# Optimization experiments

Hardware: AMD Instinct MI355X
Metric: run time of the kernel (lower is better)

## Reference

```python
import jax, jax.numpy as jnp
from jax import lax

D_MODEL = 1024
BATCH = 8
SEQ = 4096
DEPTH = 2

HEAD_DIM = 64
MIX_HEADS = D_MODEL // HEAD_DIM
A_HEADS = MIX_HEADS // 2
B_HEADS = MIX_HEADS - A_HEADS
C_HEADS = MIX_HEADS
C_KV_HEADS = max(1, C_HEADS // 8)
A_WIDTH = A_HEADS * HEAD_DIM
B_WIDTH = B_HEADS * HEAD_DIM
C_WIDTH = C_HEADS * HEAD_DIM
C_KV_WIDTH = C_KV_HEADS * HEAD_DIM
EVEN_IN = 4 * A_WIDTH + 4 * B_WIDTH
ODD_IN = 2 * C_WIDTH + 2 * C_KV_WIDTH
DILATED_PAIRS = ((128, 1), (512, 4), (2048, 16))
MOBA_BLOCK = 256
MOBA_TOPK = 3
MOBA_QCHUNK = 32
C_WINDOW = 128
BAND_BLOCK = 128
ROPE_THETA = 10000.0
NORM_EPS = 1e-6
NEG_INF = -1e30
N_EVEN = (DEPTH + 1) // 2
N_ODD = DEPTH // 2


def rms_norm(x, g):
    xf = x.astype(jnp.float32)
    xf = xf * lax.rsqrt(jnp.mean(xf * xf, axis=-1, keepdims=True) + NORM_EPS)
    return xf.astype(x.dtype) * g


def rope_tables(seq):
    pos = jnp.arange(seq, dtype=jnp.float32)
    inv_freq = ROPE_THETA ** (-jnp.arange(0, HEAD_DIM, 2, dtype=jnp.float32) / HEAD_DIM)
    ang = pos[:, None] * inv_freq[None, :]
    ang = jnp.concatenate([ang, ang], axis=-1)
    return jnp.cos(ang), jnp.sin(ang)


def apply_rope(t, cos, sin):
    tf = t.astype(jnp.float32)
    t1, t2 = jnp.split(tf, 2, axis=-1)
    rot = jnp.concatenate([-t2, t1], axis=-1)
    return (tf * cos + rot * sin).astype(t.dtype)


def qk_prep(t, g, cos, sin):
    return apply_rope(rms_norm(t, g), cos, sin)


def to_heads(t, n_heads):
    b, s, _ = t.shape
    return t.reshape(b, s, n_heads, HEAD_DIM).transpose(0, 2, 1, 3)


def from_heads(t):
    b, h, s, d = t.shape
    return t.transpose(0, 2, 1, 3).reshape(b, s, h * d)


def split_cols(t, widths):
    parts, start = [], 0
    for w in widths:
        parts.append(t[..., start:start + w])
        start += w
    return parts


def banded_attention(q, k, v, max_dist, sinks=None):
    n, hk, g, seq, d = q.shape
    nq = -(-seq // BAND_BLOCK)
    lp = nq * BAND_BLOCK
    qb = jnp.pad(q, ((0, 0), (0, 0), (0, 0), (0, lp - seq), (0, 0))).reshape(n, hk, g, nq, BAND_BLOCK, d)
    kv_pad = ((0, 0), (0, 0), (BAND_BLOCK, lp - seq), (0, 0))

    def windows(t):
        tb = jnp.pad(t, kv_pad).reshape(n, hk, nq + 1, BAND_BLOCK, d)
        return jnp.concatenate([tb[:, :, :-1], tb[:, :, 1:]], axis=3)

    kw, vw = windows(k), windows(v)
    s = jnp.einsum('nhgcqd,nhckd->nhgcqk', qb, kw, preferred_element_type=jnp.float32) * (d ** -0.5)
    blk = jnp.arange(nq)[:, None, None]
    qi = jnp.arange(BAND_BLOCK)[None, :, None]
    kj = jnp.arange(2 * BAND_BLOCK)[None, None, :]
    dist = BAND_BLOCK + qi - kj
    kpos = (blk - 1) * BAND_BLOCK + kj
    mask = (dist >= 0) & (dist <= max_dist) & (kpos >= 0)
    s = jnp.where(mask, s, NEG_INF)
    m = jnp.max(s, axis=-1)
    if sinks is not None:
        sk = sinks.astype(jnp.float32)[None, :, :, None, None]
        m = jnp.maximum(m, sk)
    p = jnp.exp(s - m[..., None])
    l = jnp.sum(p, axis=-1)
    if sinks is not None:
        l = l + jnp.exp(sk - m)
    o = jnp.einsum('nhgcqk,nhckd->nhgcqd', p, vw.astype(jnp.float32)) / l[..., None]
    lse = m + jnp.log(l)
    o = o.reshape(n, hk, g, lp, d)[:, :, :, :seq]
    lse = lse.reshape(n, hk, g, lp)[:, :, :, :seq]
    return o, lse


def dilated_mixture_attention(q, k, v):
    b, h, seq, d = q.shape
    outs, lses = [], []
    for window, dil in DILATED_PAIRS:
        sub = seq // dil

        def to_sub(t):
            return t.reshape(b, h, sub, dil, d).transpose(0, 3, 1, 2, 4).reshape(b * dil, h, sub, d)

        o, lse = banded_attention(to_sub(q)[:, :, None], to_sub(k), to_sub(v), window // dil)
        outs.append(o[:, :, 0].reshape(b, dil, h, sub, d).transpose(0, 2, 3, 1, 4).reshape(b, h, seq, d))
        lses.append(lse[:, :, 0].reshape(b, dil, h, sub).transpose(0, 2, 3, 1).reshape(b, h, seq))
    w = jax.nn.softmax(jnp.stack(lses, axis=0), axis=0)
    return jnp.sum(w[..., None] * jnp.stack(outs, axis=0), axis=0)


def moba_attention(q, k, v):
    b, h, seq, d = q.shape
    nb = -(-seq // MOBA_BLOCK)
    sp = nb * MOBA_BLOCK
    pad = ((0, 0), (0, 0), (0, sp - seq), (0, 0))
    qp, kp, vp = jnp.pad(q, pad), jnp.pad(k, pad), jnp.pad(v, pad)
    kb = kp.reshape(b, h, nb, MOBA_BLOCK, d)
    vb = vp.reshape(b, h, nb, MOBA_BLOCK, d)
    scale = d ** -0.5
    own_blk = jnp.arange(sp) // MOBA_BLOCK
    n_sel = min(MOBA_TOPK, nb - 1)
    nc = sp // MOBA_QCHUNK

    def to_chunks(t):
        return jnp.moveaxis(t.reshape(b, h, nc, MOBA_QCHUNK, t.shape[-1]), 2, 0)

    xs = [jnp.arange(nc), to_chunks(qp)]
    if n_sel > 0:
        kmean = jnp.mean(kb.astype(jnp.float32), axis=3)
        gate = jnp.einsum('bhsd,bhnd->bhsn', qp.astype(jnp.float32), kmean)
        past = jnp.arange(nb)[None, :] < own_blk[:, None]
        gate = jnp.where(past, gate, NEG_INF)
        _, sel = lax.top_k(gate, n_sel)
        sel_valid = sel < own_blk[:, None]
        xs += [to_chunks(sel), to_chunks(sel_valid)]
    bi = jnp.arange(b)[:, None, None]
    hi = jnp.arange(h)[None, :, None]
    offs = jnp.arange(MOBA_BLOCK)

    def one_chunk(args):
        c, qc = args[0], args[1]
        qpos = c * MOBA_QCHUNK + jnp.arange(MOBA_QCHUNK)
        blk = (c * MOBA_QCHUNK) // MOBA_BLOCK
        k_own = lax.dynamic_slice_in_dim(kp, blk * MOBA_BLOCK, MOBA_BLOCK, axis=2)
        v_own = lax.dynamic_slice_in_dim(vp, blk * MOBA_BLOCK, MOBA_BLOCK, axis=2)
        s_own = jnp.einsum('bhqd,bhkd->bhqk', qc, k_own, preferred_element_type=jnp.float32) * scale
        causal = (blk * MOBA_BLOCK + offs)[None, :] <= qpos[:, None]
        s_own = jnp.where(causal, s_own, NEG_INF)
        if n_sel == 0:
            p = jax.nn.softmax(s_own, axis=-1)
            return jnp.einsum('bhqk,bhkd->bhqd', p, v_own.astype(jnp.float32))
        selc, validc = args[2], args[3]
        flat = selc.reshape(b, h, MOBA_QCHUNK * n_sel)
        k_sel = kb[bi, hi, flat].reshape(b, h, MOBA_QCHUNK, n_sel * MOBA_BLOCK, d)
        v_sel = vb[bi, hi, flat].reshape(b, h, MOBA_QCHUNK, n_sel * MOBA_BLOCK, d)
        s_sel = jnp.einsum('bhqd,bhqkd->bhqk', qc, k_sel, preferred_element_type=jnp.float32) * scale
        s_sel = jnp.where(jnp.repeat(validc, MOBA_BLOCK, axis=-1), s_sel, NEG_INF)
        p = jax.nn.softmax(jnp.concatenate([s_sel, s_own], axis=-1), axis=-1)
        nsk = n_sel * MOBA_BLOCK
        return (jnp.einsum('bhqk,bhqkd->bhqd', p[..., :nsk], v_sel.astype(jnp.float32))
                + jnp.einsum('bhqk,bhkd->bhqd', p[..., nsk:], v_own.astype(jnp.float32)))

    out = lax.map(one_chunk, tuple(xs))
    return jnp.moveaxis(out, 0, 2).reshape(b, h, sp, d)[:, :, :seq]


def sliding_window_sink_attention(q, k, v, sinks):
    b, hq, seq, d = q.shape
    g = hq // C_KV_HEADS
    o, _ = banded_attention(q.reshape(b, C_KV_HEADS, g, seq, d), k, v, C_WINDOW - 1,
                            sinks.reshape(C_KV_HEADS, g))
    return o.reshape(b, hq, seq, d)


def even_layer(x, g_norm, w_in, w_out, qn_a, kn_a, qn_b, kn_b, cos, sin):
    h = rms_norm(x, g_norm)
    proj = h @ w_in
    qa, ka, va, za, qb, kb, vb, zb = split_cols(proj, [A_WIDTH] * 4 + [B_WIDTH] * 4)
    qa = qk_prep(to_heads(qa, A_HEADS), qn_a, cos, sin)
    ka = qk_prep(to_heads(ka, A_HEADS), kn_a, cos, sin)
    qb = qk_prep(to_heads(qb, B_HEADS), qn_b, cos, sin)
    kb = qk_prep(to_heads(kb, B_HEADS), kn_b, cos, sin)
    oa = dilated_mixture_attention(qa, ka, to_heads(va, A_HEADS))
    ob = moba_attention(qb, kb, to_heads(vb, B_HEADS))
    y = from_heads(jnp.concatenate([oa, ob], axis=1)).astype(x.dtype)
    z = jnp.concatenate([za, zb], axis=-1)
    return x + (y * jax.nn.silu(z)) @ w_out


def odd_layer(x, g_norm, w_in, w_out, qn_c, kn_c, sinks, cos, sin):
    h = rms_norm(x, g_norm)
    proj = h @ w_in
    qc, kc, vc, zc = split_cols(proj, [C_WIDTH, C_KV_WIDTH, C_KV_WIDTH, C_WIDTH])
    qc = qk_prep(to_heads(qc, C_HEADS), qn_c, cos, sin)
    kc = qk_prep(to_heads(kc, C_KV_HEADS), kn_c, cos, sin)
    oc = sliding_window_sink_attention(qc, kc, to_heads(vc, C_KV_HEADS), sinks)
    y = from_heads(oc).astype(x.dtype)
    return x + (y * jax.nn.silu(zc)) @ w_out


def setup_inputs(seed: int = 0) -> dict:
    key = jax.random.key(seed)
    ks = jax.random.split(key, 16)

    def normal(k, shape, scale):
        return jax.random.normal(k, shape, jnp.float32) * scale

    def gain(k, shape):
        return 1.0 + 0.05 * jax.random.normal(k, shape, jnp.float32)

    return {
        'x': normal(ks[0], (BATCH, SEQ, D_MODEL), 1.0),
        'norm_even': gain(ks[1], (N_EVEN, D_MODEL)),
        'w_in_even': normal(ks[2], (N_EVEN, D_MODEL, EVEN_IN), D_MODEL ** -0.5),
        'w_out_even': normal(ks[3], (N_EVEN, A_WIDTH + B_WIDTH, D_MODEL), (A_WIDTH + B_WIDTH) ** -0.5),
        'qnorm_a': gain(ks[4], (N_EVEN, HEAD_DIM)),
        'knorm_a': gain(ks[5], (N_EVEN, HEAD_DIM)),
        'qnorm_b': gain(ks[6], (N_EVEN, HEAD_DIM)),
        'knorm_b': gain(ks[7], (N_EVEN, HEAD_DIM)),
        'norm_odd': gain(ks[8], (N_ODD, D_MODEL)),
        'w_in_odd': normal(ks[9], (N_ODD, D_MODEL, ODD_IN), D_MODEL ** -0.5),
        'w_out_odd': normal(ks[10], (N_ODD, C_WIDTH, D_MODEL), C_WIDTH ** -0.5),
        'qnorm_c': gain(ks[11], (N_ODD, HEAD_DIM)),
        'knorm_c': gain(ks[12], (N_ODD, HEAD_DIM)),
        'sinks_c': normal(ks[13], (N_ODD, C_HEADS), 1.0),
    }


def reference(x, norm_even, w_in_even, w_out_even, qnorm_a, knorm_a, qnorm_b, knorm_b,
              norm_odd, w_in_odd, w_out_odd, qnorm_c, knorm_c, sinks_c):
    cos, sin = rope_tables(x.shape[1])
    for layer in range(DEPTH):
        i = layer // 2
        if layer % 2 == 0:
            x = even_layer(x, norm_even[i], w_in_even[i], w_out_even[i],
                           qnorm_a[i], knorm_a[i], qnorm_b[i], knorm_b[i], cos, sin)
        else:
            x = odd_layer(x, norm_odd[i], w_in_odd[i], w_out_odd[i],
                          qnorm_c[i], knorm_c[i], sinks_c[i], cos, sin)
    return x
```

## Files before the change

kernel.hip:

```cpp
#include <hip/hip_runtime.h>
#include <hip/hip_cooperative_groups.h>
#include <cstdio>
#include <cstdint>
namespace cg = cooperative_groups;
namespace pg8 {
#define PG8_LAS __attribute__((address_space(3)))
typedef unsigned short bf16_t;
typedef short bf16x8 __attribute__((ext_vector_type(8)));
typedef float f32x4 __attribute__((ext_vector_type(4)));
typedef unsigned u32x4 __attribute__((ext_vector_type(4)));
constexpr int BM = 256, BK = 64, HALF = 128, HTB = HALF * BK * 2  , STAGE_BYTES = 8 * HTB, NXCD = 8, WGM = 8;

__host__ __device__ __forceinline__ int lds_byte(int r, int c) { const int st = (r >> 4) * 2 + (c >> 5), rr = r & 15, cc = c & 31, ob = rr * 64 + cc * 2; return st * 1024 + (ob ^ (((ob >> 9) & 1) << 5)); }
__host__ __device__ __forceinline__ void stage_rc(int b, int& R, int& C) { const int st = b / 1024, sb = b % 1024, swz = sb ^ (((sb >> 9) & 1) << 5); R = (st >> 1) * 16 + swz / 64; C = (st & 1) * 32 + (swz % 64) / 2; }
__host__ __device__ __forceinline__ int perm32(int rho) { const int n = rho >> 4, i = rho & 15; return 8 * (i >> 2) + 4 * n + (i & 3); }

struct Unit { int pm, pn; };
struct Gemm { const bf16_t* A; const bf16_t* Bt; int M, N, K; };

struct StaticOrder {
    int nM, nN, nwg, G, c;
    __host__ __device__ void init(int M, int N, int G_, int c_) { nM = M / BM; nN = N / BM; nwg = nM * nN; G = G_; c = c_; }
    __host__ __device__ bool next(int i, Unit& u) const {
        const long L = (long)i * G + c; if (L >= nwg) return false;
// ... 81 lines not shown
            PG8_WAIT_L(8); PG8_BAR; PG8_WAIT_L(0); PG8_MMA(0, 0, At, B0); PG8_BAR; PG8_SCHED;
            PG8_LDB(B1, 0, 1); PG8_STAGE(PG8_SB(0, 0), b2, voffB);
            PG8_BAR; PG8_WAIT_L(0); PG8_MMA(0, 1, At, B1); PG8_BAR;
            PG8_LDA(At, 0, 1); PG8_STAGE(PG8_SA(0, 0), a2, voffA);
            PG8_BAR; PG8_WAIT_L(0); PG8_MMA(1, 0, At, B0); PG8_BAR; PG8_SCHED;
            PG8_STAGE(PG8_SB(0, 1), b2 + hstep, voffB);
            PG8_WAIT_V(6); PG8_BAR; PG8_MMA(1, 1, At, B1); PG8_BAR;
            PG8_LDB(B0, 1, 0); PG8_SCHED; PG8_LDA(At, 1, 0); PG8_STAGE(PG8_SA(0, 1), a2 + hstep, voffA);
            PG8_WAIT_L(8); PG8_BAR; PG8_WAIT_L(0); PG8_MMA(0, 0, At, B0); PG8_BAR; PG8_SCHED;
            PG8_LDB(B1, 1, 1); PG8_STAGE(PG8_SB(1, 0), b3, voffB);
            PG8_BAR; PG8_WAIT_L(0); PG8_MMA(0, 1, At, B1); PG8_BAR;
            PG8_LDA(At, 1, 1); PG8_STAGE(PG8_SA(1, 0), a3, voffA);
            PG8_BAR; PG8_WAIT_L(0); PG8_MMA(1, 0, At, B0); PG8_BAR; PG8_SCHED;
            PG8_STAGE(PG8_SB(1, 1), b3 + hstep, voffB);
            PG8_WAIT_V(6); PG8_BAR; PG8_MMA(1, 1, At, B1); PG8_BAR;
            }
        }
        if constexpr (ALIGN_EPI) { if (wr == 0) PG8_BAR; }
        if constexpr (!Epi::AFTER_DRAIN) { E(acc, cur, wr, wc, fr, fq); S.done(cur); }
        if (!has_next) break;
#pragma unroll
        for (int a = 0; a < 2; ++a)
#pragma unroll
            for (int b = 0; b < 2; ++b)
#pragma unroll
                for (int m = 0; m < 4; ++m)
#pragma unroll
                    for (int n = 0; n < 2; ++n) acc[a][b][m][n] = (f32x4){0.f, 0.f, 0.f, 0.f};
        cur = nxt; cA = nA; cB = nB; ++ui;
        if constexpr (ALIGN_EPI) { if (wr == 1) PG8_BAR; }
    }
    PG8_WAIT_V(0);
    if constexpr (!ALIGN_EPI) { if (wr == 0) PG8_BAR; }
    PG8_BAR;
    if constexpr (Epi::AFTER_DRAIN) { E.fused(acc, cur, wr, wc, fr, fq, lds, wid, lane); S.done(cur); }
#undef PG8_SA
#undef PG8_SB
#undef PG8_STAGE
#undef PG8_LDA
#undef PG8_LDB
#undef PG8_MMA
#undef PG8_WAIT_V
#undef PG8_WAIT_L
#undef PG8_BAR
#undef PG8_SCHED
}
}

using pg8::bf16_t; using pg8::bf16x8; using pg8::f32x4; using pg8::u32x4; using pg8::Unit;
typedef float f32x16 __attribute__((ext_vector_type(16)));
typedef short s16x4 __attribute__((ext_vector_type(4)));
typedef unsigned u32x2 __attribute__((ext_vector_type(2)));
typedef float f32x2 __attribute__((ext_vector_type(2)));
#define DI __device__ __forceinline__
#define LAS __attribute__((address_space(3)))

constexpr int BATCH = 8, SEQ = 4096, DM = 1024, NTOK = BATCH * SEQ;
constexpr int N_IN0 = 4096, N_IN1 = 2304;
constexpr float NORM_EPS = 1e-6f;
constexpr float SC_LOG2 = 0.125f * 1.44269504088896341f;
constexpr float NEGBIG = -1e30f;
constexpr int NTHREADS = 512;
#ifndef PH_MASK
#define PH_MASK 0x7f
#endif
#ifndef PROBE_REP
#define PROBE_REP 0
#endif
#define NREP(k) (((PROBE_REP >> (k)) & 1) ? 2 : 1)
constexpr int LDS_BYTES = 131072 + 8192;

constexpr size_t MiB = 1u << 20;
constexpr size_t WS_BT0 = 0 * MiB, WS_BT1 = 8 * MiB, WS_BT2 = 10 * MiB, WS_BT3 = 15 * MiB;
constexpr size_t WS_BAR = 17 * MiB + 512 * 1024;
constexpr size_t WS_GAINS = 17 * MiB;
constexpr size_t WS_RSTD0 = 18 * MiB, WS_CS = 19 * MiB, WS_KMP = 20 * MiB, WS_SSQ = 21 * MiB;
constexpr size_t WS_XB = 32 * MiB;
constexpr size_t WS_Y = 32 * MiB;
constexpr size_t WS_QA = 96 * MiB, WS_KA = 128 * MiB, WS_VTA = 160 * MiB, WS_QB = 192 * MiB, WS_KB = 224 * MiB, WS_VTB = 256 * MiB;
constexpr size_t WS_ZS = 288 * MiB;
constexpr size_t WS_X1 = 352 * MiB;
constexpr size_t WS_X1B = 96 * MiB;
constexpr size_t WS_QC = 160 * MiB, WS_KC = 224 * MiB, WS_VTC = 232 * MiB, WS_ZS1 = 240 * MiB;
constexpr size_t WS_END = 480 * MiB;

struct Params {
    const float* x; const float* norm_even; const float* w_in_even; const float* w_out_even;
    const float* qn_a; const float* kn_a; const float* qn_b; const float* kn_b;
    const float* norm_odd; const float* w_in_odd; const float* w_out_odd; const float* qn_c; const float* kn_c; const float* sinks;
    float* out; unsigned char* ws;
};

typedef __bf16 bf16v2 __attribute__((ext_vector_type(2)));
DI unsigned cvt_pk(float lo, float hi) { const f32x2 v = {lo, hi}; return __builtin_bit_cast(unsigned, __builtin_convertvector(v, bf16v2)); }
DI float bf_lo(unsigned u) { return __uint_as_float(u << 16); }
DI float bf_hi(unsigned u) { return __uint_as_float(u & 0xffff0000u); }

DI void p0_weight_tile(LAS float* tile, const float* W, bf16_t* Bt, int N, const float* g, bool permute, int t) {
    const int tid = threadIdx.x;
    const int ntn = N / 64, k0 = (t / ntn) * 64, n0 = (t % ntn) * 64;
    {
        const int n = tid & 63, kr = tid >> 6;
#pragma unroll
        for (int i = 0; i < 8; ++i) { const int k = kr + 8 * i; tile[k * 65 + n] = W[(size_t)(k0 + k) * N + n0 + n] * (g ? g[k0 + k] : 1.0f); }
    }
    __syncthreads();
    {
        const int nn = tid >> 3, ks = tid & 7;
        const int nlog = n0 + nn;
        const int c = permute ? ((nlog & ~255) | (((nlog >> 5) & 1) << 7) | (((nlog >> 6) & 3) << 5) | (nlog & 31)) : nlog;
        float v[8];
#pragma unroll
        for (int i = 0; i < 8; ++i) v[i] = tile[(ks * 8 + i) * 65 + nn];
        u32x4 w; w.x = cvt_pk(v[0], v[1]); w.y = cvt_pk(v[2], v[3]); w.z = cvt_pk(v[4], v[5]); w.w = cvt_pk(v[6], v[7]);
        *(u32x4*)(Bt + (size_t)c * 1024 + k0 + ks * 8) = w;
    }
    __syncthreads();
}

DI void sincos_d(double x, double& s, double& c) {
    const double kq = __builtin_rint(x * 0.63661977236758134308);
    double r = __builtin_fma(-kq, 1.57079632679489655800e+00, x); r = __builtin_fma(-kq, 6.12323399573676603587e-17, r);
    const int q = ((int)kq) & 3;
    const double r2 = r * r;
    const double sp = r * (1.0 + r2 * (-1.0 / 6 + r2 * (1.0 / 120 + r2 * (-1.0 / 5040 + r2 * (1.0 / 362880 + r2 * (-1.0 / 39916800 + r2 * (1.0 / 6227020800.0)))))));
    const double cp = 1.0 + r2 * (-0.5 + r2 * (1.0 / 24 + r2 * (-1.0 / 720 + r2 * (1.0 / 40320 + r2 * (-1.0 / 3628800 + r2 * (1.0 / 479001600.0 + r2 * (-1.0 / 87178291200.0)))))));
    s = (q == 0) ? sp : (q == 1) ? cp : (q == 2) ? -sp : -cp;
    c = (q == 0) ? cp : (q == 1) ? -sp : (q == 2) ? -cp : sp;
}

DI void p0_prologue(const Params& P, LAS unsigned char* lds) {
    unsigned char* ws = P.ws;
    const int tid = threadIdx.x, lane = tid & 63, wid = tid >> 6;
    const int G = gridDim.x, bid = blockIdx.x;
    {
        bf16_t* xb = (bf16_t*)(ws + WS_XB); float* rstd = (float*)(ws + WS_RSTD0);
        for (int row = bid * 8 + wid; row < NTOK; row += G * 8) {
            const f32x4* xr = (const f32x4*)(P.x + (size_t)row * DM);
            float ss = 0.f;
#pragma unroll
            for (int i = 0; i < 4; ++i) {
                const f32x4 v = xr[lane + 64 * i];
                ss += v[0] * v[0] + v[1] * v[1] + v[2] * v[2] + v[3] * v[3];
                u32x2 w; w.x = cvt_pk(v[0], v[1]); w.y = cvt_pk(v[2], v[3]);
                *(u32x2*)(xb + (size_t)row * DM + 4 * (lane + 64 * i)) = w;
            }
#pragma unroll
            for (int o = 32; o >= 1; o >>= 1) ss += __shfl_xor(ss, o);
            if (lane == 0) rstd[row] = rsqrtf(ss * (1.0f / DM) + NORM_EPS);
        }
    }
    if (bid == 0 && tid < 64) {
        float* gw = (float*)(ws + WS_GAINS);
        gw[tid] = P.qn_a[tid]; gw[64 + tid] = P.kn_a[tid]; gw[128 + tid] = P.qn_b[tid]; gw[192 + tid] = P.kn_b[tid]; gw[256 + tid] = P.qn_c[tid]; gw[320 + tid] = P.kn_c[tid];
        if (tid < 16) gw[384 + tid] = P.sinks[tid];
        float ma = fabsf(P.qn_a[tid]), mb = fabsf(P.kn_a[tid]), mc = fabsf(P.qn_b[tid]), md = fabsf(P.kn_b[tid]), me = fabsf(P.qn_c[tid]), mf = fabsf(P.kn_c[tid]);
#pragma unroll
        for (int o = 32; o >= 1; o >>= 1) { ma = fmaxf(ma, __shfl_xor(ma, o)); mb = fmaxf(mb, __shfl_xor(mb, o)); mc = fmaxf(mc, __shfl_xor(mc, o)); md = fmaxf(md, __shfl_xor(md, o)); me = fmaxf(me, __shfl_xor(me, o)); mf = fmaxf(mf, __shfl_xor(mf, o)); }
        if (tid == 0) { const float c = 8.0f * 1.44269504088896341f * 1.01f; gw[400] = c * ma * mb; gw[401] = c * mc * md; gw[402] = c * me * mf; }
    }
    {
        f32x2* cs = (f32x2*)(ws + WS_CS);
        for (int e = bid * NTHREADS + tid; e < SEQ * 32; e += G * NTHREADS) {
            const int pos = e >> 5, i = e & 31;
            double f = 1.0;
            for (int k = 0; k < i; ++k) f *= 0.7498942093324558;
// ... 229 lines not shown
        u32x4 p;
        p.x = cvt_pk(s[8 * s2 + 0], s[8 * s2 + 1]); p.y = cvt_pk(s[8 * s2 + 2], s[8 * s2 + 3]);
        p.z = cvt_pk(s[8 * s2 + 4], s[8 * s2 + 5]); p.w = cvt_pk(s[8 * s2 + 6], s[8 * s2 + 7]);
        const bf16x8 pb = __builtin_bit_cast(bf16x8, p);
        st.o0 = MFMA32(vf[0][s2], pb, st.o0);
        st.o1 = MFMA32(vf[1][s2], pb, st.o1);
    }
}
DI void pack_p(bf16x8 (&pb)[2], const f32x16& s, bool lane_ok) {
    const unsigned lm = lane_ok ? 0xffffffffu : 0u;
#pragma unroll
    for (int s2 = 0; s2 < 2; ++s2) {
        u32x4 p;
        p.x = cvt_pk(s[8 * s2 + 0], s[8 * s2 + 1]) & lm; p.y = cvt_pk(s[8 * s2 + 2], s[8 * s2 + 3]) & lm;
        p.z = cvt_pk(s[8 * s2 + 4], s[8 * s2 + 5]) & lm; p.w = cvt_pk(s[8 * s2 + 6], s[8 * s2 + 7]) & lm;
        pb[s2] = __builtin_bit_cast(bf16x8, p);
    }
}
DI bf16x8 load_vfrag1(LAS unsigned char* vb, int dt, int s2) {
    const s16x4 lo = __builtin_amdgcn_ds_read_tr16_b64_v4i16((LAS s16x4*)(vb + (16 * s2) * TROW + 64 * dt));
    const s16x4 hi4 = __builtin_amdgcn_ds_read_tr16_b64_v4i16((LAS s16x4*)(vb + (16 * s2 + 8) * TROW + 64 * dt));
    return __builtin_shufflevector(lo, hi4, 0, 1, 2, 3, 4, 5, 6, 7);
}
DI void core2(QT& a, QT& b, LAS unsigned char* buf, int dist0a, int dist0b, int kstride, int hi, bool elem, bool oka, bool okb, float m0, int lane) {
    const int r = lane & 31, h = lane >> 5;
    f32x16 sa, sb;
    {
        const float c = -m0;
        const f32x16 cinit = {c, c, c, c, c, c, c, c, c, c, c, c, c, c, c, c};
        const bf16x8 kf = *(const LAS bf16x8*)(buf + r * TROW + h * 16); sa = MFMA32(kf, a.qf[0], cinit); sb = MFMA32(kf, b.qf[0], cinit);
    }
#pragma unroll
    for (int ks = 1; ks < 4; ++ks) { const bf16x8 kf = *(const LAS bf16x8*)(buf + r * TROW + (2 * ks + h) * 16); sa = MFMA32(kf, a.qf[ks], sa); sb = MFMA32(kf, b.qf[ks], sb); }
    LAS unsigned char* vb = buf + 32 * TROW + (4 * h + ((lane & 15) >> 2)) * TROW + 32 * ((lane >> 4) & 1) + 8 * (lane & 3);
    softmax_p(a.st, sa, dist0a, kstride, hi, oka, elem);
    {
        bf16x8 pa[2]; pack_p(pa, sa, oka);
#pragma unroll
        for (int s2 = 0; s2 < 2; ++s2) {
            const bf16x8 v0 = load_vfrag1(vb, 0, s2), v1 = load_vfrag1(vb, 1, s2);
            a.st.o0 = MFMA32(v0, pa[s2], a.st.o0); a.st.o1 = MFMA32(v1, pa[s2], a.st.o1);
        }
    }
    softmax_p(b.st, sb, dist0b, kstride, hi, okb, elem);
    {
        bf16x8 pb[2]; pack_p(pb, sb, okb);
#pragma unroll
        for (int s2 = 0; s2 < 2; ++s2) {
            const bf16x8 v0 = load_vfrag1(vb, 0, s2), v1 = load_vfrag1(vb, 1, s2);
            b.st.o0 = MFMA32(v0, pb[s2], b.st.o0); b.st.o1 = MFMA32(v1, pb[s2], b.st.o1);
        }
    }
}
DI bool band_all_ok(int dist0, int kstride, int hi, int h) {
    const int d_first = dist0 + kstride * 4 * h, d_last = d_first - 31 * kstride;
    return (d_last >= 0) && (d_first <= hi);
}
DI void band2(QT& a, QT& b, LAS unsigned char* buf, int dist0a, int dist0b, int kstride, int hi, int who, float m0, int lane) {
    const bool oka = who != 1, okb = who != 0;
    const bool allok = (!oka || band_all_ok(dist0a, kstride, hi, lane >> 5)) && (!okb || band_all_ok(dist0b, kstride, hi, lane >> 5));
    const bool elem = __builtin_amdgcn_ballot_w64(!allok) != 0ull;
    core2(a, b, buf, dist0a, dist0b, kstride, hi, elem, oka, okb, m0, lane);
}

DI void attn_finish(ASt& st, float sink_l2, float m0, const bf16_t* zs, bf16_t* y, size_t rowoff  , int h) {
    float l = st.l + __shfl_xor(st.l, 32);
    l += (sink_l2 > -1e29f) ? __builtin_amdgcn_exp2f(sink_l2 - m0) : 0.f;
    const float inv = 1.0f / l;
#pragma unroll
    for (int dt = 0; dt < 2; ++dt)
#pragma unroll
        for (int g = 0; g < 4; ++g) {
            const size_t off = rowoff + 32 * dt + 8 * g + 4 * h;
            const u32x2 z = *(const u32x2*)(zs + off);
            const float v0 = (dt ? st.o1[4 * g + 0] : st.o0[4 * g + 0]) * inv * bf_lo(z.x);
            const float v1 = (dt ? st.o1[4 * g + 1] : st.o0[4 * g + 1]) * inv * bf_hi(z.x);
            const float v2 = (dt ? st.o1[4 * g + 2] : st.o0[4 * g + 2]) * inv * bf_lo(z.y);
            const float v3 = (dt ? st.o1[4 * g + 3] : st.o0[4 * g + 3]) * inv * bf_hi(z.y);
            u32x2 w; w.x = cvt_pk(v0, v1); w.y = cvt_pk(v2, v3);
            *(u32x2*)(y + off) = w;
        }
}

DI bool a_tile_desc(int tau, int ra, int i0, int& kbase, int& kstride, int& hi, int& who) {
    if (tau < 10) { const int t = (tau < 5) ? tau : tau - 5; const int jb = i0 - 128 + 32 * t; who = (tau < 5) ? 0 : 1; kbase = ra + 8 * who + 16 * jb; kstride = 16; hi = 2048; return jb >= 0; }
    who = 2;
    if (tau < 18) { const int ub = 4 * i0 - 128 + 32 * (tau - 10); kbase = (ra & 3) + 4 * ub; kstride = 4; hi = 512; return ub >= 0; }
    { const int kb = 16 * i0 - 128 + 32 * (tau - 18); kbase = kb; kstride = 1; hi = 128; return kb >= 0; }
}
DI int a_next(int tau, int ra, int i0) { int t = tau + 1, kb, ks, hi, who; while (t < 38 && !a_tile_desc(t, ra, i0, kb, ks, hi, who)) ++t; return t; }
DI void attn_a_item(unsigned char* ws, LAS unsigned char* buf, int bh, int ra, int i0, int lane) {
    const int r = lane & 31, h = lane >> 5;
    const bf16_t* Q = (const bf16_t*)(ws + WS_QA) + (size_t)bh * SEQ * 64;
    const bf16_t* K = (const bf16_t*)(ws + WS_KA) + (size_t)bh * SEQ * 64;
    const bf16_t* V = (const bf16_t*)(ws + WS_VTA) + (size_t)bh * SEQ * 64;
    const int qpa = ra + 16 * (i0 + r), qpb = qpa + 8;
    const float m0 = ((const float*)(ws + WS_GAINS))[400];
    QT a, b; qt_init(a, Q + (size_t)qpa * 64, h); qt_init(b, Q + (size_t)qpb * 64, h);
    TileRegs tr;
    int tc = a_next(-1, ra, i0);
    { int kb, ks, hi, who; (void)a_tile_desc(tc, ra, i0, kb, ks, hi, who); tile_gload(tr, K, V, kb, ks, lane); }
    for (;;) {
        tile_lds_write(buf, tr, lane);
        const int tn = a_next(tc, ra, i0);
        if (tn < 38) { int kb, ks, hi, who; (void)a_tile_desc(tn, ra, i0, kb, ks, hi, who); tile_gload(tr, K, V, kb, ks, lane); }
        {
            int kb, ks, hi, who; (void)a_tile_desc(tc, ra, i0, kb, ks, hi, who);
            const int d0a = qpa - kb - ks * 4 * h, d0b = qpb - kb - ks * 4 * h;
            band2(a, b, buf, d0a, d0b, ks, hi, who, m0, lane);
        }
        if (tn >= 38) break;
        tc = tn;
    }
    const int bb = bh >> 3, head = bh & 7;
    attn_finish(a.st, NEGBIG, m0, (const bf16_t*)(ws + WS_ZS), (bf16_t*)(ws + WS_Y), ((size_t)bb * SEQ + qpa) * DM + head * 64, h);
    attn_finish(b.st, NEGBIG, m0, (const bf16_t*)(ws + WS_ZS), (bf16_t*)(ws + WS_Y), ((size_t)bb * SEQ + qpb) * DM + head * 64, h);
}

DI unsigned moba_select(const bf16x8 (&qf)[4], LAS float* km, int qblk, int h) {
    float v1 = -3e38f, v2 = -3e38f, v3 = -3e38f; int i1 = 31, i2 = 31, i3 = 31;
    for (int n = 0; n < qblk; ++n) {
        float g = 0.f;
#pragma unroll
        for (int ks = 0; ks < 4; ++ks) {
            const LAS f32x4* kp = (const LAS f32x4*)(km + n * 64 + 16 * ks + 8 * h);
            const f32x4 x = kp[0], y = kp[1];
            const u32x4 qu = __builtin_bit_cast(u32x4, qf[ks]);
            g += bf_lo(qu.x) * x[0] + bf_hi(qu.x) * x[1] + bf_lo(qu.y) * x[2] + bf_hi(qu.y) * x[3]
               + bf_lo(qu.z) * y[0] + bf_hi(qu.z) * y[1] + bf_lo(qu.w) * y[2] + bf_hi(qu.w) * y[3];
        }
        g += __shfl_xor(g, 32);
        if (g > v1) { v3 = v2; i3 = i2; v2 = v1; i2 = i1; v1 = g; i1 = n; }
        else if (g > v2) { v3 = v2; i3 = i2; v2 = g; i2 = n; }
        else if (g > v3) { v3 = g; i3 = n; }
    }
    unsigned sel = 0u;
    if (i1 < 16) sel |= 1u << i1;
    if (i2 < 16) sel |= 1u << i2;
    if (i3 < 16) sel |= 1u << i3;
    return sel;
}
DI void attn_b_item(unsigned char* ws, LAS unsigned char* buf, LAS float* km  , int bh, int qblk, int w4, int lane) {
    const int r = lane & 31, h = lane >> 5;
    const bf16_t* Q = (const bf16_t*)(ws + WS_QB) + (size_t)bh * SEQ * 64;
    const bf16_t* K = (const bf16_t*)(ws + WS_KB) + (size_t)bh * SEQ * 64;
    const bf16_t* V = (const bf16_t*)(ws + WS_VTB) + (size_t)bh * SEQ * 64;
    const int qpa = qblk * 256 + w4 * 64 + r, qpb = qpa + 32;
    const float m0 = ((const float*)(ws + WS_GAINS))[401];
    QT a, b; qt_init(a, Q + (size_t)qpa * 64, h); qt_init(b, Q + (size_t)qpb * 64, h);
    const unsigned sela = moba_select(a.qf, km, qblk, h), selb = moba_select(b.qf, km, qblk, h);
    unsigned uni = 0u;
    for (int n = 0; n < qblk; ++n) { if (__builtin_amdgcn_ballot_w64(((sela | selb) >> n) & 1u) != 0ull) uni |= 1u << n; }
    uni |= 1u << qblk;
    const int own_tiles = 2 * w4 + 2;
    TileRegs tr;
#define B_ADV(n_, T_, ok_) do { const int cnt_ = ((n_) == qblk) ? own_tiles : 8; if (++(T_) >= cnt_) { const unsigned rest_ = uni & ~((2u << (n_)) - 1u); if (rest_) { (n_) = __builtin_ctz(rest_); (T_) = 0; } else (ok_) = false; } } while (0)
    int nc = __builtin_ctz(uni), Tc = 0; bool okc = true;
    tile_gload(tr, K, V, nc * 256, 1, lane);
    for (;;) {
        tile_lds_write(buf, tr, lane);
        int nl = nc, Tl = Tc; bool okl = true; B_ADV(nl, Tl, okl);
        if (okl) tile_gload(tr, K, V, nl * 256 + 32 * Tl, 1, lane);
        {
            const int kb = nc * 256 + 32 * Tc;
            const bool own = (nc == qblk);
            const bool oka = own ? (Tc <= 2 * w4) : (((sela >> nc) & 1u) != 0u), okb = own ? true : (((selb >> nc) & 1u) != 0u);
            core2(a, b, buf, qpa - kb - 4 * h, qpb - kb - 4 * h, 1, 0x7fffffff, own && (Tc >= 2 * w4), oka, okb, m0, lane);
        }
        if (!okl) break;
        nc = nl; Tc = Tl;
    }
#undef B_ADV
    const int bb = bh >> 3, head = 8 + (bh & 7);
    attn_finish(a.st, NEGBIG, m0, (const bf16_t*)(ws + WS_ZS), (bf16_t*)(ws + WS_Y), ((size_t)bb * SEQ + qpa) * DM + head * 64, h);
    attn_finish(b.st, NEGBIG, m0, (const bf16_t*)(ws + WS_ZS), (bf16_t*)(ws + WS_Y), ((size_t)bb * SEQ + qpb) * DM + head * 64, h);
}

DI void attn_c_item(unsigned char* ws, LAS unsigned char* buf, int b, int hq, int chunk, int wid, int lane) {
    const int r = lane & 31, h = lane >> 5, kvh = hq >> 3;
    const bf16_t* Qa = (const bf16_t*)(ws + WS_QC) + ((size_t)b * 16 + hq) * SEQ * 64;
    const bf16_t* K = (const bf16_t*)(ws + WS_KC) + ((size_t)b * 2 + kvh) * SEQ * 64;
    const bf16_t* V = (const bf16_t*)(ws + WS_VTC) + ((size_t)b * 2 + kvh) * SEQ * 64;
    const int t0 = chunk * 256 + wid * 32, qpos = t0 + r;
    const float m0 = ((const float*)(ws + WS_GAINS))[402];
    QT qa, qb; qt_init(qa, Qa + (size_t)qpos * 64, h); qt_init(qb, Qa + (size_t)SEQ * 64 + (size_t)qpos * 64, h);
    TileRegs tr;
    int T = (t0 >= 128) ? 0 : (128 - t0) / 32;
    tile_gload(tr, K, V, t0 - 128 + 32 * T, 1, lane);
    for (;;) {
        tile_lds_write(buf, tr, lane);
        const bool have = (T + 1) < 5;
        if (have) tile_gload(tr, K, V, t0 - 128 + 32 * (T + 1), 1, lane);
        const int d0 = qpos - (t0 - 128 + 32 * T) - 4 * h;
        band2(qa, qb, buf, d0, d0, 1, 127, 2, m0, lane);
// ... 41 lines not shown
        if (sum == G) break;
        __builtin_amdgcn_s_sleep(1);
        if ((++sp & 255u) == 0u) { if (xb_ld(&bar[XB_TMO])) break; if (sp > XB_SPIN_CAP) { atomicAdd(&bar[XB_TMO], 1u); break; } }
    }
    nloc = mine > 0u ? mine : 1u; nx = cnt > 0u ? cnt : 1u;
}

__device__ __forceinline__ void xcd_barrier(const XcdBarrier& b) {
    asm volatile("s_waitcnt vmcnt(0)" ::: "memory");
    __syncthreads();
    if (threadIdx.x == 0) {
        unsigned* bar = b.bar;
        __builtin_amdgcn_s_waitcnt(0);
        unsigned nloc = b.st[0], nx = b.st[1];
        if (nloc == 0u) { xcd_barrier_complete(bar, b.x, nloc, nx); b.st[0] = nloc; b.st[1] = nx; }
        const unsigned old = xb_add(&bar[XB_XSUB(b.x)], 1u);
        const unsigned gen = old / nloc;
        if (old + 1u == (gen + 1u) * nloc) {
            __builtin_amdgcn_fence(__ATOMIC_RELEASE, "agent");
            asm volatile("s_waitcnt vmcnt(0)" ::: "memory");
            const unsigned og = xb_add(&bar[XB_TOP], 1u);
            const unsigned tg = og / nx;
            if (og + 1u == (tg + 1u) * nx) xb_add(&bar[XB_TOPGEN], 1u);
            else XB_SPIN(xb_ld(&bar[XB_TOPGEN]) == tg, bar);
            __builtin_amdgcn_fence(__ATOMIC_ACQUIRE, "agent");
            xb_add(&bar[XB_XGEN(b.x)], 1u);
            asm volatile("s_waitcnt vmcnt(0)" ::: "memory");
        } else {
            XB_SPIN(xb_ld(&bar[XB_XGEN(b.x)]) == gen, bar);
            __builtin_amdgcn_fence(__ATOMIC_ACQUIRE, "agent");
            asm volatile("s_waitcnt vmcnt(0)" ::: "memory");
        }
    }
    __syncthreads();
}


__global__ void __launch_bounds__(NTHREADS) fwd_megakernel(Params P) {
    extern __shared__ __attribute__((aligned(16))) unsigned char lds_raw[];
    cg::grid_group grid = cg::this_grid();
    LAS unsigned char* lds = (LAS unsigned char*)lds_raw;
    unsigned char* ws = P.ws;
    const int G = gridDim.x, bid = blockIdx.x;
    volatile LAS unsigned* xb_st = (volatile LAS unsigned*)(lds + LDS_BYTES - 16);
    if (threadIdx.x == 0) { xb_st[0] = 0u; xb_st[1] = 0u; }
    __syncthreads();
    const XcdBarrier xbar = xcd_barrier_post((unsigned*)(ws + WS_BAR), xb_st);
#define PHASE_IDS() int tid_l = threadIdx.x; asm volatile("" : "+v"(tid_l)); const int tid = tid_l, lane = tid & 63, wid = __builtin_amdgcn_readfirstlane(tid >> 6); (void)lane; (void)wid

    if constexpr (PH_MASK & 1) { for (int rep = 0; rep < NREP(0); ++rep) p0_prologue(P, lds); }
    if (G == 0x7fffffff) grid.sync();
    xcd_barrier(xbar);

    if constexpr ((PH_MASK & 2) != 0) {
        pg8::Gemm g{(const bf16_t*)(ws + WS_XB), (const bf16_t*)(ws + WS_BT0), NTOK, N_IN0, DM};
        pg8::StaticOrder S; S.init(NTOK, N_IN0, G, bid);
        EpiIn E{0, ws};
        for (int rep = 0; rep < NREP(1); ++rep) pg8::gemm_phase<EpiIn, pg8::StaticOrder, true, true>(lds, g, S, E);
    }
    xcd_barrier(xbar);

    if constexpr ((PH_MASK & 4) != 0) {
        PHASE_IDS();
        LAS float* km = (LAS float*)(lds + 8 * TBUF);
        LAS unsigned char* buf = lds + wid * TBUF;
        const float* kmp = (const float*)(ws + WS_KMP);
#define P2_DECODE(it_) const int itt = (it_) & 511, j = itt >> 8, c = itt & 255, xcd = c & 7, slot = c >> 3, idx = j * 32 + slot;   \
                       const int bh = xcd * 8 + (idx >> 3), sub = idx & 7; (void)j
#define P2_STAGE_KM(tab_, bh_) do { for (int e = tid; e < 1024; e += NTHREADS) km[(tab_) * 1024 + e] = kmp[(size_t)(bh_) * 1024 + e] + kmp[(size_t)(64 + (bh_)) * 1024 + e]; } while (0)
        for (int rep = 0; rep < 2; ++rep) {
            if (rep == 0 || NREP(2) == 2) {
                __syncthreads();
                { int k = 0; for (int it = bid; it < 512 && k < 2; it += G, ++k) { P2_DECODE(it); (void)sub; P2_STAGE_KM(k, bh); } }
                __syncthreads();
                int k = 0;
                for (int it = bid; it < 512; it += G, ++k) {
                    P2_DECODE(it);
                    if (k >= 2) { __syncthreads(); P2_STAGE_KM(k & 1, bh); __syncthreads(); }
                    const bool lo = (wid < 4) != ((k & 1) != 0);
                    attn_b_item(ws, buf, km + (k & 1) * 1024, bh, lo ? sub : 15 - sub, wid & 3, lane);
                }
            }
            if (rep == 0 || NREP(7) == 2) {
                for (int it = 512 + bid; it < 1024; it += G) { P2_DECODE(it); attn_a_item(ws, buf, bh, wid, sub * 32, lane); }
            }
        }
#undef P2_DECODE
#undef P2_STAGE_KM
    }
    xcd_barrier(xbar);

    if constexpr ((PH_MASK & 8) != 0) {
        pg8::Gemm g{(const bf16_t*)(ws + WS_Y), (const bf16_t*)(ws + WS_BT1), NTOK, DM, DM};
        pg8::StaticOrder S; S.init(NTOK, DM, G, bid);
        EpiOut E{P.x, (float*)(ws + WS_X1), (bf16_t*)(ws + WS_X1B), (float*)(ws + WS_SSQ)};
        for (int rep = 0; rep < NREP(3); ++rep) pg8::gemm_phase<EpiOut, pg8::StaticOrder, true, true>(lds, g, S, E);
    }
    xcd_barrier(xbar);

    if constexpr ((PH_MASK & 16) != 0) {
        pg8::Gemm g{(const bf16_t*)(ws + WS_X1B), (const bf16_t*)(ws + WS_BT2), NTOK, N_IN1, DM};
        pg8::StaticOrder S; S.init(NTOK, N_IN1, G, bid);
        EpiIn E{1, ws};
        for (int rep = 0; rep < NREP(4); ++rep) pg8::gemm_phase<EpiIn, pg8::StaticOrder, true, true>(lds, g, S, E);
    }
    xcd_barrier(xbar);

    if constexpr ((PH_MASK & 32) != 0) {
        PHASE_IDS();
        for (int rep = 0; rep < NREP(5); ++rep)
        for (int it = bid; it < 1024; it += G) {
            const int j = it >> 8, c = it & 255, xcd = c & 7, slot = c >> 3, idx = j * 32 + slot;
            const int bkv = xcd * 2 + (idx >> 6), rem = idx & 63, hq = (bkv & 1) * 8 + 2 * (rem >> 4), chunk = rem & 15;
            attn_c_item(ws, lds + wid * TBUF, bkv >> 1, hq, chunk, wid, lane);
        }
    }
    xcd_barrier(xbar);

    if constexpr ((PH_MASK & 64) != 0) {
        pg8::Gemm g{(const bf16_t*)(ws + WS_Y), (const bf16_t*)(ws + WS_BT3), NTOK, DM, DM};
        pg8::StaticOrder S; S.init(NTOK, DM, G, bid);
        EpiOut E{(const float*)(ws + WS_X1), P.out, nullptr, nullptr};
        for (int rep = 0; rep < NREP(6); ++rep) pg8::gemm_phase<EpiOut, pg8::StaticOrder, true, true>(lds, g, S, E);
    }
}

extern "C" void kernel_launch(void* const* d_in, const int* in_sizes, int n_in, void* d_out, int out_size, void* d_ws, size_t ws_size, hipStream_t stream) {
    static int grid_blocks = 0;
    if (grid_blocks == 0) {
        if (n_in != 14 || in_sizes[0] != NTOK * DM || out_size != NTOK * DM || ws_size < WS_END) {
            fprintf(stderr, "kernel_launch: unexpected shapes (n_in %d in0 %d out %d ws %zu)\n", n_in, n_in > 0 ? in_sizes[0] : -1, out_size, ws_size); grid_blocks = -1; return; }
        int dev = 0, cus = 0, per_cu = 0;
        hipGetDevice(&dev);
        hipDeviceGetAttribute(&cus, hipDeviceAttributeMultiprocessorCount, dev);
        if (hipFuncSetAttribute((const void*)fwd_megakernel, hipFuncAttributeMaxDynamicSharedMemorySize, LDS_BYTES) != hipSuccess) {
            fprintf(stderr, "kernel_launch: hipFuncSetAttribute failed\n"); grid_blocks = -1; return; }
        if (hipOccupancyMaxActiveBlocksPerMultiprocessor(&per_cu, (const void*)fwd_megakernel, NTHREADS, LDS_BYTES) != hipSuccess || per_cu < 1) {
            fprintf(stderr, "kernel_launch: occupancy query gave %d\n", per_cu); per_cu = 1; (void)hipGetLastError(); }
        grid_blocks = cus * 1;
        if (per_cu < 1) grid_blocks = -1;
    }
    if (grid_blocks < 0) return;
    Params p{};
    p.x = (const float*)d_in[0]; p.norm_even = (const float*)d_in[1]; p.w_in_even = (const float*)d_in[2]; p.w_out_even = (const float*)d_in[3];
    p.qn_a = (const float*)d_in[4]; p.kn_a = (const float*)d_in[5]; p.qn_b = (const float*)d_in[6]; p.kn_b = (const float*)d_in[7];
    p.norm_odd = (const float*)d_in[8]; p.w_in_odd = (const float*)d_in[9]; p.w_out_odd = (const float*)d_in[10];
    p.qn_c = (const float*)d_in[11]; p.kn_c = (const float*)d_in[12]; p.sinks = (const float*)d_in[13];
    p.out = (float*)d_out; p.ws = (unsigned char*)d_ws;
    if (hipMemsetAsync((unsigned char*)d_ws + WS_BAR, 0, XCD_BAR_WORDS * 4, stream) != hipSuccess) { fprintf(stderr, "kernel_launch: memset failed\n"); return; }
    void* args[] = {&p};
    hipError_t e = hipLaunchCooperativeKernel((const void*)fwd_megakernel, dim3(grid_blocks), dim3(NTHREADS), args, LDS_BYTES, stream);
    if (e != hipSuccess) fprintf(stderr, "cooperative launch failed: %s (grid %d)\n", hipGetErrorString(e), grid_blocks);
}
```

Measured before the change: 1.179 ms.

## Split dilated attention into contiguous-window pass and strided passes via global exchange

New measurement: 1.159 ms. About the same (-1.7%).

```diff
diff --git a/kernel.hip b/kernel.hip
--- a/kernel.hip
+++ b/kernel.hip
@@ -187,6 +187,7 @@
 constexpr size_t WS_X1 = 352 * MiB;
 constexpr size_t WS_X1B = 96 * MiB;
 constexpr size_t WS_QC = 160 * MiB, WS_KC = 224 * MiB, WS_VTC = 232 * MiB, WS_ZS1 = 240 * MiB;
+constexpr size_t WS_EXO = 352 * MiB, WS_EXL = 416 * MiB;
 constexpr size_t WS_END = 480 * MiB;
 
 struct Params {
@@ -582,14 +583,45 @@
         }
 }
 
+DI void attn_a_y(unsigned char* ws, LAS unsigned char* buf, int bh, int t0, int lane) {
+    const int r = lane & 31, h = lane >> 5;
+    const bf16_t* Q = (const bf16_t*)(ws + WS_QA) + (size_t)bh * SEQ * 64;
+    const bf16_t* K = (const bf16_t*)(ws + WS_KA) + (size_t)bh * SEQ * 64;
+    const bf16_t* V = (const bf16_t*)(ws + WS_VTA) + (size_t)bh * SEQ * 64;
+    const int qpa = t0 + r, qpb = qpa + 32;
+    const float m0 = ((const float*)(ws + WS_GAINS))[400];
+    QT a, b; qt_init(a, Q + (size_t)qpa * 64, h); qt_init(b, Q + (size_t)qpb * 64, h);
+    TileRegs tr;
+    int T = (t0 >= 128) ? 0 : (128 - t0) / 32;
+    tile_gload(tr, K, V, t0 - 128 + 32 * T, 1, lane);
+    for (;;) {
+        tile_lds_write(buf, tr, lane);
+        const bool have = (T + 1) < 6;
+        if (have) tile_gload(tr, K, V, t0 - 128 + 32 * (T + 1), 1, lane);
+        const int kb = t0 - 128 + 32 * T;
+        band2(a, b, buf, qpa - kb - 4 * h, qpb - kb - 4 * h, 1, 128, 2, m0, lane);
+        if (!have) break;
+        ++T;
+    }
+    const float la = a.st.l + __shfl_xor(a.st.l, 32), lb = b.st.l + __shfl_xor(b.st.l, 32);
+    float* exa = (float*)(ws + WS_EXO) + ((size_t)bh * SEQ + qpa) * 64 + 4 * h;
+    float* exb = exa + 32 * 64;
+#pragma unroll
+    for (int g = 0; g < 4; ++g) {
+        *(f32x4*)(exa + 8 * g) = (f32x4){a.st.o0[4 * g], a.st.o0[4 * g + 1], a.st.o0[4 * g + 2], a.st.o0[4 * g + 3]};
+        *(f32x4*)(exa + 32 + 8 * g) = (f32x4){a.st.o1[4 * g], a.st.o1[4 * g + 1], a.st.o1[4 * g + 2], a.st.o1[4 * g + 3]};
+        *(f32x4*)(exb + 8 * g) = (f32x4){b.st.o0[4 * g], b.st.o0[4 * g + 1], b.st.o0[4 * g + 2], b.st.o0[4 * g + 3]};
+        *(f32x4*)(exb + 32 + 8 * g) = (f32x4){b.st.o1[4 * g], b.st.o1[4 * g + 1], b.st.o1[4 * g + 2], b.st.o1[4 * g + 3]};
+    }
+    if (h == 0) { float* exl = (float*)(ws + WS_EXL) + (size_t)bh * SEQ; exl[qpa] = la; exl[qpb] = lb; }
+}
 DI bool a_tile_desc(int tau, int ra, int i0, int& kbase, int& kstride, int& hi, int& who) {
     if (tau < 10) { const int t = (tau < 5) ? tau : tau - 5; const int jb = i0 - 128 + 32 * t; who = (tau < 5) ? 0 : 1; kbase = ra + 8 * who + 16 * jb; kstride = 16; hi = 2048; return jb >= 0; }
     who = 2;
-    if (tau < 18) { const int ub = 4 * i0 - 128 + 32 * (tau - 10); kbase = (ra & 3) + 4 * ub; kstride = 4; hi = 512; return ub >= 0; }
-    { const int kb = 16 * i0 - 128 + 32 * (tau - 18); kbase = kb; kstride = 1; hi = 128; return kb >= 0; }
-}
-DI int a_next(int tau, int ra, int i0) { int t = tau + 1, kb, ks, hi, who; while (t < 38 && !a_tile_desc(t, ra, i0, kb, ks, hi, who)) ++t; return t; }
-DI void attn_a_item(unsigned char* ws, LAS unsigned char* buf, int bh, int ra, int i0, int lane) {
+    { const int ub = 4 * i0 - 128 + 32 * (tau - 10); kbase = (ra & 3) + 4 * ub; kstride = 4; hi = 512; return ub >= 0; }
+}
+DI int a_next(int tau, int ra, int i0) { int t = tau + 1, kb, ks, hi, who; while (t < 18 && !a_tile_desc(t, ra, i0, kb, ks, hi, who)) ++t; return t; }
+DI void attn_a_x(unsigned char* ws, LAS unsigned char* buf, int bh, int ra, int i0, int lane) {
     const int r = lane & 31, h = lane >> 5;
     const bf16_t* Q = (const bf16_t*)(ws + WS_QA) + (size_t)bh * SEQ * 64;
     const bf16_t* K = (const bf16_t*)(ws + WS_KA) + (size_t)bh * SEQ * 64;
@@ -597,19 +629,31 @@
     const int qpa = ra + 16 * (i0 + r), qpb = qpa + 8;
     const float m0 = ((const float*)(ws + WS_GAINS))[400];
     QT a, b; qt_init(a, Q + (size_t)qpa * 64, h); qt_init(b, Q + (size_t)qpb * 64, h);
+    {
+        const float* exa = (const float*)(ws + WS_EXO) + ((size_t)bh * SEQ + qpa) * 64 + 4 * h;
+        const float* exb = exa + 8 * 64;
+#pragma unroll
+        for (int g = 0; g < 4; ++g) {
+            const f32x4 a0 = *(const f32x4*)(exa + 8 * g), a1 = *(const f32x4*)(exa + 32 + 8 * g), b0 = *(const f32x4*)(exb + 8 * g), b1 = *(const f32x4*)(exb + 32 + 8 * g);
+#pragma unroll
+            for (int j = 0; j < 4; ++j) { a.st.o0[4 * g + j] = a0[j]; a.st.o1[4 * g + j] = a1[j]; b.st.o0[4 * g + j] = b0[j]; b.st.o1[4 * g + j] = b1[j]; }
+        }
+        const float* exl = (const float*)(ws + WS_EXL) + (size_t)bh * SEQ;
+        a.st.l = (h == 0) ? exl[qpa] : 0.f; b.st.l = (h == 0) ? exl[qpb] : 0.f;
+    }
     TileRegs tr;
     int tc = a_next(-1, ra, i0);
     { int kb, ks, hi, who; (void)a_tile_desc(tc, ra, i0, kb, ks, hi, who); tile_gload(tr, K, V, kb, ks, lane); }
     for (;;) {
         tile_lds_write(buf, tr, lane);
         const int tn = a_next(tc, ra, i0);
-        if (tn < 38) { int kb, ks, hi, who; (void)a_tile_desc(tn, ra, i0, kb, ks, hi, who); tile_gload(tr, K, V, kb, ks, lane); }
+        if (tn < 18) { int kb, ks, hi, who; (void)a_tile_desc(tn, ra, i0, kb, ks, hi, who); tile_gload(tr, K, V, kb, ks, lane); }
         {
             int kb, ks, hi, who; (void)a_tile_desc(tc, ra, i0, kb, ks, hi, who);
             const int d0a = qpa - kb - ks * 4 * h, d0b = qpb - kb - ks * 4 * h;
             band2(a, b, buf, d0a, d0b, ks, hi, who, m0, lane);
         }
-        if (tn >= 38) break;
+        if (tn >= 18) break;
         tc = tn;
     }
     const int bb = bh >> 3, head = bh & 7;
@@ -817,7 +861,12 @@
                 }
             }
             if (rep == 0 || NREP(7) == 2) {
-                for (int it = 512 + bid; it < 1024; it += G) { P2_DECODE(it); attn_a_item(ws, buf, bh, wid, sub * 32, lane); }
+                for (int it = 512 + bid; it < 1024; it += G) {
+                    P2_DECODE(it);
+                    attn_a_y(ws, buf, bh, sub * 512 + wid * 64, lane);
+                    __syncthreads();
+                    attn_a_x(ws, buf, bh, wid, sub * 32, lane);
+                }
             }
         }
 #undef P2_DECODE
```
